# Performance work log

Measured on AMD Instinct MI355X. Metric: run time of the kernel, lower is better.

The kernel has to match this reference:

```python
"""One layer of a hybrid bidirectional encoder (parallel S5 state-space branch + differential-attention branch,
Griffin-style gated merge, Mamba-style SiLU gate paths, T5 relative-position bias, Gemma-3n per-layer inputs),
applied with the same weights to two request groups.

Inputs:
  x_prompt (BATCH, SEQ, D_MODEL), x_sample (DEC_BATCH, DEC_SEQ, D_MODEL)
  p_prompt (DEPTH, BATCH, SEQ, 256), p_sample (DEPTH, DEC_BATCH, DEC_SEQ, 256)
  weights (stacked over DEPTH where per-layer; rel_bias and final_g shared)
Outputs: (y_prompt (BATCH, SEQ, D_MODEL), y_sample (DEC_BATCH, DEC_SEQ, D_MODEL))
"""
import math
import jax, jax.numpy as jnp
from jax import lax
import numpy as np

D_MODEL = 2048
BATCH = 4
SEQ = 4096
DEPTH = 1
DEC_BATCH = 16
DEC_SEQ = 2048

SSM_WIDTH = 1024
SSM_GROUP = 16
SSM_GROUPS = SSM_WIDTH // SSM_GROUP
SSM_STATE = 64
ATT_HEADS = 4
ATT_HEAD_DIM = 128
ATT_V_DIM = 2 * ATT_HEAD_DIM
ATT_QK_WIDTH = ATT_HEADS * 2 * ATT_HEAD_DIM
ATT_WIDTH = ATT_HEADS * ATT_V_DIM
Q_BLOCK = 128
NUM_BUCKETS = 32
MAX_DISTANCE = 128
PLE_DIM = 256
IN_WIDTH = 2 * SSM_WIDTH + 2 * ATT_QK_WIDTH + 2 * ATT_WIDTH + 2 * D_MODEL
EPS = 1e-6


def rmsnorm(x, g):
    xf = x.astype(jnp.float32)
    y = xf * lax.rsqrt(jnp.mean(xf * xf, axis=-1, keepdims=True) + EPS) * g.astype(jnp.float32)
    return y.astype(x.dtype)


def rel_bucket(rel):
    half = NUM_BUCKETS // 2
    max_exact = half // 2
    ret = (rel > 0).astype(jnp.int32) * half
    n = jnp.abs(rel)
    nf = jnp.maximum(n, 1).astype(jnp.float32)
    large = max_exact + (jnp.log(nf / max_exact) / math.log(MAX_DISTANCE / max_exact)
                         * (half - max_exact)).astype(jnp.int32)
    large = jnp.minimum(large, half - 1)
    return ret + jnp.where(n < max_exact, n, large)


def _scan_combine(e1, e2):
    a1r, a1i, b1r, b1i = e1
    a2r, a2i, b2r, b2i = e2
    ar = a1r * a2r - a1i * a2i
    ai = a1r * a2i + a1i * a2r
    br = a2r * b1r - a2i * b1i + b2r
    bi = a2r * b1i + a2i * b1r + b2i
    return ar, ai, br, bi


def s5_direction(u, lam_re, lam_im, log_dt, b_re, b_im, c_re, c_im, reverse):
    lam_re = lam_re.astype(jnp.float32)
    lam_im = lam_im.astype(jnp.float32)
    dt = jnp.exp(log_dt.astype(jnp.float32))[:, None]
    mag = jnp.exp(lam_re * dt)
    ab_re = mag * jnp.cos(lam_im * dt)
    ab_im = mag * jnp.sin(lam_im * dt)
    den = lam_re * lam_re + lam_im * lam_im
    nr = ab_re - 1.0
    ni = ab_im
    k_re = (nr * lam_re + ni * lam_im) / den
    k_im = (ni * lam_re - nr * lam_im) / den
    b_re = b_re.astype(jnp.float32)
    b_im = b_im.astype(jnp.float32)
    bb_re = k_re[..., None] * b_re - k_im[..., None] * b_im
    bb_im = k_re[..., None] * b_im + k_im[..., None] * b_re
    if reverse:
        u = jnp.flip(u, axis=1)
    br = jnp.einsum('blgc,gnc->lbgn', u, bb_re)
    bi = jnp.einsum('blgc,gnc->lbgn', u, bb_im)
    l = u.shape[1]
    ar = jnp.broadcast_to(ab_re, (l, 1) + ab_re.shape)
    ai = jnp.broadcast_to(ab_im, (l, 1) + ab_im.shape)
    _, _, hr, hi = lax.associative_scan(_scan_combine, (ar, ai, br, bi), axis=0)
    y = (jnp.einsum('lbgn,gcn->blgc', hr, c_re.astype(jnp.float32))
         - jnp.einsum('lbgn,gcn->blgc', hi, c_im.astype(jnp.float32)))
    if reverse:
        y = jnp.flip(y, axis=1)
    return y


def diff_attention(q, k, v, rel_bias, lam):
    b, l = q.shape[0], q.shape[1]
    nb = l // Q_BLOCK
    scale = ATT_HEAD_DIM ** -0.5
    qb = q.reshape(b, nb, Q_BLOCK, ATT_HEADS, 2, ATT_HEAD_DIM).swapaxes(0, 1)
    starts = jnp.arange(nb, dtype=jnp.int32) * Q_BLOCK
    kpos = jnp.arange(l, dtype=jnp.int32)
    vf = v.astype(jnp.float32)

    def block(args):
        qi, start = args
        qpos = start + jnp.arange(Q_BLOCK, dtype=jnp.int32)
        bias = rel_bias[rel_bucket(kpos[None, :] - qpos[:, None])].astype(jnp.float32)
        bias = jnp.transpose(bias, (2, 0, 1))
        s = jnp.einsum('bqhcd,bkhcd->bhcqk', qi, k).astype(jnp.float32) * scale + bias[None, :, None]
        pr = jax.nn.softmax(s, axis=-1)
        w = pr[:, :, 0] - lam * pr[:, :, 1]
        return jnp.einsum('bhqk,bkhe->bqhe', w, vf)

    o = lax.map(block, (qb, starts))
    return o.swapaxes(0, 1).reshape(b, l, ATT_HEADS, ATT_V_DIM)


def trunk(x, p, rel_bias, norm_g, w_in, ssm_lambda_re, ssm_lambda_im, ssm_log_dt,
          ssm_b_re, ssm_b_im, ssm_c_re, ssm_c_im, ssm_d, glu_w, glu_b,
          lam_q1, lam_k1, lam_q2, lam_k2, subln_g, w_branch_s, w_branch_a, w_out,
          ple_norm_g, ple_gate_w, ple_proj_w, final_g):
    b, l = x.shape[0], x.shape[1]
    h = x
    sizes = (SSM_WIDTH, SSM_WIDTH, ATT_QK_WIDTH, ATT_QK_WIDTH, ATT_WIDTH, ATT_WIDTH, D_MODEL, D_MODEL)
    cuts = [int(c) for c in np.cumsum(sizes)[:-1]]
    for i in range(DEPTH):
        hn = rmsnorm(h, norm_g[i])
        proj = hn @ w_in[i]
        s_x, s_z, q, k, v, a_z, g_s, g_a = jnp.split(proj, cuts, axis=-1)

        u = s_x.astype(jnp.float32).reshape(b, l, SSM_GROUPS, SSM_GROUP)
        y = (s5_direction(u, ssm_lambda_re[i, 0], ssm_lambda_im[i, 0], ssm_log_dt[i, 0],
                          ssm_b_re[i, 0], ssm_b_im[i, 0], ssm_c_re[i, 0], ssm_c_im[i, 0], False)
             + s5_direction(u, ssm_lambda_re[i, 1], ssm_lambda_im[i, 1], ssm_log_dt[i, 1],
                            ssm_b_re[i, 1], ssm_b_im[i, 1], ssm_c_re[i, 1], ssm_c_im[i, 1], True)
             + ssm_d[i].astype(jnp.float32).reshape(SSM_GROUPS, SSM_GROUP) * u)
        y = jax.nn.gelu(y.reshape(b, l, SSM_WIDTH))
        y = y * jax.nn.sigmoid(y @ glu_w[i].astype(jnp.float32) + glu_b[i].astype(jnp.float32))
        y = (y * jax.nn.silu(s_z.astype(jnp.float32))).astype(x.dtype)
        y_s = y @ w_branch_s[i]

        lam_init = 0.8 - 0.6 * math.exp(-0.3 * i)
        lam = (jnp.exp(jnp.sum(lam_q1[i].astype(jnp.float32) * lam_k1[i].astype(jnp.float32)))
               - jnp.exp(jnp.sum(lam_q2[i].astype(jnp.float32) * lam_k2[i].astype(jnp.float32)))
               + lam_init)
        qh = q.reshape(b, l, ATT_HEADS, 2, ATT_HEAD_DIM)
        kh = k.reshape(b, l, ATT_HEADS, 2, ATT_HEAD_DIM)
        vh = v.reshape(b, l, ATT_HEADS, ATT_V_DIM)
        o = diff_attention(qh, kh, vh, rel_bias, lam)
        o = rmsnorm(o, subln_g[i]) * (1.0 - lam_init)
        o = (o.reshape(b, l, ATT_WIDTH) * jax.nn.silu(a_z.astype(jnp.float32))).astype(x.dtype)
        y_a = o @ w_branch_a[i]

        merged = jax.nn.sigmoid(g_s) * y_s + jax.nn.sigmoid(g_a) * y_a
        h = h + (merged @ w_out[i]).astype(h.dtype)

        gate = jax.nn.sigmoid(rmsnorm(h, ple_norm_g[i]) @ ple_gate_w[i])
        h = h + (gate * (p[i] @ ple_proj_w[i])).astype(h.dtype)
    return rmsnorm(h, final_g)


def setup_inputs(seed: int = 0) -> dict:
    key = jax.random.key(seed)
    ks = jax.random.split(key, 32)
    f32 = jnp.float32
    nrm = lambda k, s, sc: jax.random.normal(k, s, f32) * sc
    n_idx = jnp.arange(SSM_STATE, dtype=f32)
    lam_re = -0.5 + nrm(ks[8], (DEPTH, 2, SSM_GROUPS, SSM_STATE), 0.01)
    lam_im = math.pi * n_idx + nrm(ks[9], (DEPTH, 2, SSM_GROUPS, SSM_STATE), 0.01)
    log_dt = jax.random.uniform(ks[10], (DEPTH, 2, SSM_GROUPS), f32, math.log(1e-3), math.log(1e-1))
    return {
        "x_prompt": nrm(ks[0], (BATCH, SEQ, D_MODEL), 1.0),
        "x_sample": nrm(ks[1], (DEC_BATCH, DEC_SEQ, D_MODEL), 1.0),
        "p_prompt": nrm(ks[2], (DEPTH, BATCH, SEQ, PLE_DIM), 1.0),
        "p_sample": nrm(ks[3], (DEPTH, DEC_BATCH, DEC_SEQ, PLE_DIM), 1.0),
        "rel_bias": nrm(ks[4], (NUM_BUCKETS, ATT_HEADS), 0.5),
        "norm_g": 1.0 + nrm(ks[5], (DEPTH, D_MODEL), 0.02),
        "w_in": nrm(ks[6], (DEPTH, D_MODEL, IN_WIDTH), D_MODEL ** -0.5),
        "ssm_lambda_re": lam_re,
        "ssm_lambda_im": lam_im,
        "ssm_log_dt": log_dt,
        "ssm_b_re": nrm(ks[11], (DEPTH, 2, SSM_GROUPS, SSM_STATE, SSM_GROUP), (2 * SSM_GROUP) ** -0.5),
        "ssm_b_im": nrm(ks[12], (DEPTH, 2, SSM_GROUPS, SSM_STATE, SSM_GROUP), (2 * SSM_GROUP) ** -0.5),
        "ssm_c_re": nrm(ks[13], (DEPTH, 2, SSM_GROUPS, SSM_GROUP, SSM_STATE), (2 * SSM_STATE) ** -0.5),
        "ssm_c_im": nrm(ks[14], (DEPTH, 2, SSM_GROUPS, SSM_GROUP, SSM_STATE), (2 * SSM_STATE) ** -0.5),
        "ssm_d": nrm(ks[15], (DEPTH, SSM_WIDTH), 1.0),
        "glu_w": nrm(ks[16], (DEPTH, SSM_WIDTH, SSM_WIDTH), SSM_WIDTH ** -0.5),
        "glu_b": nrm(ks[17], (DEPTH, SSM_WIDTH), 0.02),
        "lam_q1": nrm(ks[18], (DEPTH, ATT_HEAD_DIM), 0.1),
        "lam_k1": nrm(ks[19], (DEPTH, ATT_HEAD_DIM), 0.1),
        "lam_q2": nrm(ks[20], (DEPTH, ATT_HEAD_DIM), 0.1),
        "lam_k2": nrm(ks[21], (DEPTH, ATT_HEAD_DIM), 0.1),
        "subln_g": 1.0 + nrm(ks[22], (DEPTH, ATT_V_DIM), 0.02),
        "w_branch_s": nrm(ks[23], (DEPTH, SSM_WIDTH, D_MODEL), SSM_WIDTH ** -0.5),
        "w_branch_a": nrm(ks[24], (DEPTH, ATT_WIDTH, D_MODEL), ATT_WIDTH ** -0.5),
        "w_out": nrm(ks[25], (DEPTH, D_MODEL, D_MODEL), D_MODEL ** -0.5),
        "ple_norm_g": 1.0 + nrm(ks[26], (DEPTH, D_MODEL), 0.02),
        "ple_gate_w": nrm(ks[27], (DEPTH, D_MODEL, D_MODEL), D_MODEL ** -0.5),
        "ple_proj_w": nrm(ks[28], (DEPTH, PLE_DIM, D_MODEL), PLE_DIM ** -0.5),
        "final_g": 1.0 + nrm(ks[29], (D_MODEL,), 0.02),
    }


def reference(x_prompt, x_sample, p_prompt, p_sample, rel_bias, norm_g, w_in,
              ssm_lambda_re, ssm_lambda_im, ssm_log_dt, ssm_b_re, ssm_b_im, ssm_c_re, ssm_c_im,
              ssm_d, glu_w, glu_b, lam_q1, lam_k1, lam_q2, lam_k2, subln_g,
              w_branch_s, w_branch_a, w_out, ple_norm_g, ple_gate_w, ple_proj_w, final_g):
    weights = (rel_bias, norm_g, w_in, ssm_lambda_re, ssm_lambda_im, ssm_log_dt,
               ssm_b_re, ssm_b_im, ssm_c_re, ssm_c_im, ssm_d, glu_w, glu_b,
               lam_q1, lam_k1, lam_q2, lam_k2, subln_g, w_branch_s, w_branch_a, w_out,
               ple_norm_g, ple_gate_w, ple_proj_w, final_g)
    y_prompt = trunk(x_prompt, p_prompt, *weights)
    y_sample = trunk(x_sample, p_sample, *weights)
    return (y_prompt, y_sample)
```

## Files before the change

kernel.hip:

```cpp
#include <hip/hip_runtime.h>
#include <hip/hip_cooperative_groups.h>
#include <cstdio>
#include <cstdint>
namespace cg = cooperative_groups;

#define LAS __attribute__((address_space(3)))
typedef unsigned short bf16_t;
typedef short bf16x8 __attribute__((ext_vector_type(8)));
typedef short s16x4 __attribute__((ext_vector_type(4)));
typedef float f32x2 __attribute__((ext_vector_type(2)));
typedef float f32x4 __attribute__((ext_vector_type(4)));
typedef float f32x16 __attribute__((ext_vector_type(16)));
typedef unsigned u32x2 __attribute__((ext_vector_type(2)));
typedef unsigned u32x4 __attribute__((ext_vector_type(4)));

constexpr int T_P = 16384, T_ALL = 49152, DM = 2048, INW = 10240, PLE = 256;
constexpr int COL_SX = 0, COL_SZ = 1024, COL_Q = 2048, COL_K = 3072, COL_V = 4096, COL_AZ = 5120, COL_GS = 6144, COL_GA = 8192;
constexpr int COL_HB = 2048, COL_PP = 4096, COL_H2 = 0;
constexpr float EPS = 1e-6f;
constexpr float LOG2E = 1.4426950408889634f;
constexpr size_t MiB = 1048576;
constexpr size_t WS_P = 0;
constexpr size_t WS_WGLU = 960 * MiB;
constexpr size_t WS_WBS = WS_WGLU + 2 * MiB;
// ... 125 lines not shown
#pragma unroll
                for (int m = 0; m < 4; ++m)
#pragma unroll
                    for (int n = 0; n < 2; ++n) acc[a][b][m][n] = (f32x4){0.f, 0.f, 0.f, 0.f};
        cur = nxt; cA = nA; cB = nB; ++ui;
    }
    PG8_WAIT_V(0);
    if (wr == 0) PG8_BAR;
    PG8_BAR;
#undef PG8_SA
#undef PG8_SB
#undef PG8_STAGE
#undef PG8_LDA
#undef PG8_LDB
#undef PG8_MMA
#undef PG8_WAIT_V
#undef PG8_WAIT_L
#undef PG8_BAR
#undef PG8_SCHED
}
}

typedef f32x4 AccT[2][2][4][2];

struct EpiG1 {
    static constexpr bool PERM = true;
    bf16_t* P; const float* rstd1;
    __device__ __forceinline__ void operator()(const AccT& acc, const pg8::Unit& u, int wr, int wc, int fr, int fq) const {
        const int row0 = u.pm * 256 + wr * 64 + fr, col0 = u.pn * 256 + wc * 32 + 8 * fq;
        const int pn = u.pn; const int mode = (pn >= 24) ? 2 : ((pn >= 4 && pn < 8) || (pn >= 20)) ? 1 : 0;
#pragma unroll
        for (int ai = 0; ai < 2; ++ai)
#pragma unroll
            for (int m = 0; m < 4; ++m) { const int row = row0 + ai * 128 + m * 16; bf16_t* rowp = P + (size_t)row * INW + col0;
#pragma unroll
                for (int bj = 0; bj < 2; ++bj) { float v[8];
#pragma unroll
                    for (int j = 0; j < 4; ++j) { v[j] = acc[ai][bj][m][0][j]; v[4 + j] = acc[ai][bj][m][1][j]; }
                    if (mode == 1) {
#pragma unroll
                        for (int j = 0; j < 8; ++j) v[j] = siluf_(v[j]); }
                    else if (mode == 2) {
#pragma unroll
                        for (int j = 0; j < 8; ++j) v[j] = sigmoidf_(v[j]); }
                    u32x4 w; w.x = cvt_pk_bf16(v[0], v[1]); w.y = cvt_pk_bf16(v[2], v[3]); w.z = cvt_pk_bf16(v[4], v[5]); w.w = cvt_pk_bf16(v[6], v[7]);
                    *(u32x4*)(rowp + bj * 128) = w; } }
    }
};
struct EpiD1 {
    static constexpr bool PERM = true;
    const bf16_t* P; const float* glu_b; bf16_t* Y2;
    __device__ __forceinline__ void operator()(const AccT& acc, const pg8::Unit& u, int wr, int wc, int fr, int fq) const {
        const int row0 = u.pm * 256 + wr * 64 + fr, col0 = u.pn * 256 + wc * 32 + 8 * fq;
        u32x4 pk[2][4][2];
#pragma unroll
        for (int ai = 0; ai < 2; ++ai)
#pragma unroll
            for (int m = 0; m < 4; ++m)
#pragma unroll
                for (int bj = 0; bj < 2; ++bj) { const f32x4 a0 = acc[ai][bj][m][0], a1 = acc[ai][bj][m][1];
                    pk[ai][m][bj].x = cvt_pk_bf16(a0[0], a0[1]); pk[ai][m][bj].y = cvt_pk_bf16(a0[2], a0[3]); pk[ai][m][bj].z = cvt_pk_bf16(a1[0], a1[1]); pk[ai][m][bj].w = cvt_pk_bf16(a1[2], a1[3]); }
        f32x4 b0[2], b1[2];
#pragma unroll
        for (int bj = 0; bj < 2; ++bj) { b0[bj] = *(const f32x4*)(glu_b + col0 + bj * 128); b1[bj] = *(const f32x4*)(glu_b + col0 + bj * 128 + 4); }
        u32x4 yg[2][4][2], sz[2][4][2];
#pragma unroll
        for (int ai = 0; ai < 2; ++ai)
#pragma unroll
            for (int m = 0; m < 4; ++m)
#pragma unroll
                for (int bj = 0; bj < 2; ++bj) { const bf16_t* pr = P + (size_t)(row0 + ai * 128 + m * 16) * INW + col0 + bj * 128;
                    yg[ai][m][bj] = *(const u32x4*)(pr + COL_SX); sz[ai][m][bj] = *(const u32x4*)(pr + COL_SZ); }
#pragma unroll
        for (int ai = 0; ai < 2; ++ai)
#pragma unroll
            for (int m = 0; m < 4; ++m)
#pragma unroll
                for (int bj = 0; bj < 2; ++bj) { const int row = row0 + ai * 128 + m * 16, col = col0 + bj * 128; const u32x4 q = pk[ai][m][bj], g = yg[ai][m][bj], z = sz[ai][m][bj];
                    const f32x4 t0 = (f32x4){bf_lo(q.x), bf_hi(q.x), bf_lo(q.y), bf_hi(q.y)} + b0[bj], t1 = (f32x4){bf_lo(q.z), bf_hi(q.z), bf_lo(q.w), bf_hi(q.w)} + b1[bj]; float v[8];
                    v[0] = bf_lo(g.x) * sigmoidf_(t0[0]) * bf_lo(z.x); v[1] = bf_hi(g.x) * sigmoidf_(t0[1]) * bf_hi(z.x);
                    v[2] = bf_lo(g.y) * sigmoidf_(t0[2]) * bf_lo(z.y); v[3] = bf_hi(g.y) * sigmoidf_(t0[3]) * bf_hi(z.y);
                    v[4] = bf_lo(g.z) * sigmoidf_(t1[0]) * bf_lo(z.z); v[5] = bf_hi(g.z) * sigmoidf_(t1[1]) * bf_hi(z.z);
                    v[6] = bf_lo(g.w) * sigmoidf_(t1[2]) * bf_lo(z.w); v[7] = bf_hi(g.w) * sigmoidf_(t1[3]) * bf_hi(z.w);
                    u32x4 w; w.x = cvt_pk_bf16(v[0], v[1]); w.y = cvt_pk_bf16(v[2], v[3]); w.z = cvt_pk_bf16(v[4], v[5]); w.w = cvt_pk_bf16(v[6], v[7]);
                    *(u32x4*)(Y2 + (size_t)row * 1024 + col) = w; }
    }
};
template <int MODE> struct EpiGate {
    static constexpr bool PERM = true;
    bf16_t* P;
    __device__ __forceinline__ void operator()(const AccT& acc, const pg8::Unit& u, int wr, int wc, int fr, int fq) const {
        const int row0 = u.pm * 256 + wr * 64 + fr, col0 = u.pn * 256 + wc * 32 + 8 * fq;
        u32x4 pk[2][4][2], gs[2][4][2], ga[2][4][2];
        if (MODE == 1) {
#pragma unroll
            for (int ai = 0; ai < 2; ++ai)
#pragma unroll
                for (int m = 0; m < 4; ++m)
#pragma unroll
                    for (int bj = 0; bj < 2; ++bj) { const f32x4 a0 = acc[ai][bj][m][0], a1 = acc[ai][bj][m][1];
                        pk[ai][m][bj].x = cvt_pk_bf16(a0[0], a0[1]); pk[ai][m][bj].y = cvt_pk_bf16(a0[2], a0[3]); pk[ai][m][bj].z = cvt_pk_bf16(a1[0], a1[1]); pk[ai][m][bj].w = cvt_pk_bf16(a1[2], a1[3]); }
        }
        if (MODE != 2) {
#pragma unroll
            for (int ai = 0; ai < 2; ++ai)
#pragma unroll
                for (int m = 0; m < 4; ++m)
#pragma unroll
                    for (int bj = 0; bj < 2; ++bj) { const bf16_t* pr = P + (size_t)(row0 + ai * 128 + m * 16) * INW + col0 + bj * 128;
                        gs[ai][m][bj] = *(const u32x4*)(pr + COL_GS); if (MODE == 1) ga[ai][m][bj] = *(const u32x4*)(pr + COL_GA); }
        }
#pragma unroll
        for (int ai = 0; ai < 2; ++ai)
#pragma unroll
            for (int m = 0; m < 4; ++m)
#pragma unroll
                for (int bj = 0; bj < 2; ++bj) { bf16_t* pr = P + (size_t)(row0 + ai * 128 + m * 16) * INW + col0 + bj * 128; float v[8];
                    if (MODE == 2) { const f32x4 a0 = acc[ai][bj][m][0], a1 = acc[ai][bj][m][1]; v[0] = a0[0]; v[1] = a0[1]; v[2] = a0[2]; v[3] = a0[3]; v[4] = a1[0]; v[5] = a1[1]; v[6] = a1[2]; v[7] = a1[3]; }
                    else if (MODE == 0) { const f32x4 a0 = acc[ai][bj][m][0], a1 = acc[ai][bj][m][1]; const u32x4 g = gs[ai][m][bj];
                        v[0] = bf_lo(g.x) * a0[0]; v[1] = bf_hi(g.x) * a0[1]; v[2] = bf_lo(g.y) * a0[2]; v[3] = bf_hi(g.y) * a0[3];
                        v[4] = bf_lo(g.z) * a1[0]; v[5] = bf_hi(g.z) * a1[1]; v[6] = bf_lo(g.w) * a1[2]; v[7] = bf_hi(g.w) * a1[3]; }
                    else { const u32x4 g = gs[ai][m][bj], h = ga[ai][m][bj], q = pk[ai][m][bj];
                        v[0] = bf_lo(g.x) + bf_lo(h.x) * bf_lo(q.x); v[1] = bf_hi(g.x) + bf_hi(h.x) * bf_hi(q.x); v[2] = bf_lo(g.y) + bf_lo(h.y) * bf_lo(q.y); v[3] = bf_hi(g.y) + bf_hi(h.y) * bf_hi(q.y);
                        v[4] = bf_lo(g.z) + bf_lo(h.z) * bf_lo(q.z); v[5] = bf_hi(g.z) + bf_hi(h.z) * bf_hi(q.z); v[6] = bf_lo(g.w) + bf_lo(h.w) * bf_lo(q.w); v[7] = bf_hi(g.w) + bf_hi(h.w) * bf_hi(q.w); }
                    u32x4 w; w.x = cvt_pk_bf16(v[0], v[1]); w.y = cvt_pk_bf16(v[2], v[3]); w.z = cvt_pk_bf16(v[4], v[5]); w.w = cvt_pk_bf16(v[6], v[7]);
                    *(u32x4*)(pr + (MODE == 2 ? COL_PP : COL_GS)) = w; }
    }
};
struct EpiD3 {
    static constexpr bool PERM = false;
    const float* xp; const float* xs; bf16_t* P; float* ss2;
    __device__ __forceinline__ void operator()(const AccT& acc, const pg8::Unit& u, int wr, int wc, int fr, int fq) const {
        const int row0 = u.pm * 256 + wr * 64 + fr, col0 = u.pn * 256 + wc * 32 + 4 * fq;
        const float* xbase = (u.pm * 256 < T_P) ? xp : xs - (size_t)T_P * DM;
        u32x2 pk[2][4][2][2];
#pragma unroll
        for (int ai = 0; ai < 2; ++ai)
#pragma unroll
            for (int m = 0; m < 4; ++m)
#pragma unroll
                for (int bj = 0; bj < 2; ++bj)
#pragma unroll
                    for (int n = 0; n < 2; ++n) { const f32x4 a = acc[ai][bj][m][n]; pk[ai][m][bj][n].x = cvt_pk_bf16(a[0], a[1]); pk[ai][m][bj][n].y = cvt_pk_bf16(a[2], a[3]); }
        f32x4 xv[2][4][2][2];
#pragma unroll
        for (int ai = 0; ai < 2; ++ai)
#pragma unroll
            for (int m = 0; m < 4; ++m)
#pragma unroll
                for (int bj = 0; bj < 2; ++bj)
#pragma unroll
                    for (int n = 0; n < 2; ++n) xv[ai][m][bj][n] = *(const f32x4*)(xbase + (size_t)(row0 + ai * 128 + m * 16) * DM + col0 + bj * 128 + n * 16);
#pragma unroll
        for (int ai = 0; ai < 2; ++ai)
#pragma unroll
            for (int m = 0; m < 4; ++m) { const int row = row0 + ai * 128 + m * 16; float s = 0.f;
#pragma unroll
                for (int bj = 0; bj < 2; ++bj)
#pragma unroll
                    for (int n = 0; n < 2; ++n) { const int col = col0 + bj * 128 + n * 16; const u32x2 q = pk[ai][m][bj][n];
                        const f32x4 h = xv[ai][m][bj][n] + (f32x4){bf_lo(q.x), bf_hi(q.x), bf_lo(q.y), bf_hi(q.y)};
                        u32x2 w; w.x = cvt_pk_bf16(h[0], h[1]); w.y = cvt_pk_bf16(h[2], h[3]); *(u32x2*)(P + (size_t)row * INW + COL_HB + col) = w;
                        s += (h[0] * h[0] + h[1] * h[1]) + (h[2] * h[2] + h[3] * h[3]); }
                s += __shfl_xor(s, 16); s += __shfl_xor(s, 32);
                if (fq == 0) atomicAdd(ss2 + row, s); }
    }
};
struct EpiD4 {
    static constexpr bool PERM = false;
    bf16_t* P; const float* ss2; float* ss3;
    __device__ __forceinline__ void operator()(const AccT& acc, const pg8::Unit& u, int wr, int wc, int fr, int fq) const {
        const int row0 = u.pm * 256 + wr * 64 + fr, col0 = u.pn * 256 + wc * 32 + 4 * fq;
        u32x2 pk[2][4][2][2];
#pragma unroll
        for (int ai = 0; ai < 2; ++ai)
#pragma unroll
            for (int m = 0; m < 4; ++m)
#pragma unroll
                for (int bj = 0; bj < 2; ++bj)
// ... 54 lines not shown
        for (int r = 0; r < 16; ++r) p0[r] = fmaf(p0[r], C, tb[(r & 3) + 8 * (r >> 2)]);
    }
}
__device__ __forceinline__ void softmax_tile(f32x16& p0, float& m_reg, float& l_reg, float& alpha, int k0, const BiasCtx& B, bf16x8& pa0, bf16x8& pa1) {
    constexpr float C = SCALE * LOG2E;
    const bool farL = (k0 + 31 - B.qlo <= -91), farR = (k0 - (B.qlo + 31) >= 91);
    float mn;
    if (farL || farR) {
        const float cb = farL ? B.cL : B.cR;
        float pmax = p0[0];
#pragma unroll
        for (int r = 1; r < 16; ++r) pmax = fmaxf(pmax, p0[r]);
        { auto rr = __builtin_amdgcn_permlane32_swap(__float_as_uint(pmax), __float_as_uint(pmax), false, false);
          pmax = fmaxf(__uint_as_float(rr[0]), __uint_as_float(rr[1])); }
        pmax = fmaf(pmax, C, cb);
        if (__builtin_expect(__all(pmax - m_reg <= THR2), 1)) { mn = m_reg; alpha = 1.f; }
        else { mn = fmaxf(m_reg, pmax); alpha = __builtin_amdgcn_exp2f(m_reg - mn); m_reg = mn; }
        const float off = cb - mn;
#pragma unroll
        for (int r = 0; r < 16; ++r) p0[r] = __builtin_amdgcn_exp2f(fmaf(p0[r], C, off));
    } else {
        add_bias(p0, k0, B);
        float pmax = p0[0];
#pragma unroll
        for (int r = 1; r < 16; ++r) pmax = fmaxf(pmax, p0[r]);
        { auto rr = __builtin_amdgcn_permlane32_swap(__float_as_uint(pmax), __float_as_uint(pmax), false, false);
          pmax = fmaxf(__uint_as_float(rr[0]), __uint_as_float(rr[1])); }
        if (__builtin_expect(__all(pmax - m_reg <= THR2), 1)) { mn = m_reg; alpha = 1.f; }
        else { mn = fmaxf(m_reg, pmax); alpha = __builtin_amdgcn_exp2f(m_reg - mn); m_reg = mn; }
#pragma unroll
        for (int r = 0; r < 16; ++r) p0[r] = __builtin_amdgcn_exp2f(p0[r] - mn);
    }
    float ps = 0;
#pragma unroll
    for (int r = 0; r < 16; ++r) ps += p0[r];
    { auto rr = __builtin_amdgcn_permlane32_swap(__float_as_uint(ps), __float_as_uint(ps), false, false);
      ps = __uint_as_float(rr[0]) + __uint_as_float(rr[1]); }
    l_reg = l_reg * alpha + ps;
#define PK4(P, BASE, OUT) do { unsigned a0 = cvt_pk_bf16(P[BASE + 0], P[BASE + 1]), a1 = cvt_pk_bf16(P[BASE + 2], P[BASE + 3]);   \
    unsigned b0 = cvt_pk_bf16(P[BASE + 4], P[BASE + 5]), b1 = cvt_pk_bf16(P[BASE + 6], P[BASE + 7]);                              \
    auto r0 = __builtin_amdgcn_permlane32_swap(a0, b0, false, false); auto r1 = __builtin_amdgcn_permlane32_swap(a1, b1, false, false); \
    u32x4 w = {r0[0], r1[0], r0[1], r1[1]}; OUT = *reinterpret_cast<bf16x8*>(&w); } while (0)
    PK4(p0, 0, pa0); PK4(p0, 8, pa1);
#undef PK4
}
__device__ __forceinline__ void qkt(f32x16& p0, const char* Ks, const bf16x8* qr, const int* ko) {
    p0 = f32x16{};
#define KFR(d0) (*reinterpret_cast<const bf16x8*>(Ks + ko[(d0) & 3] + ((d0) >> 2) * 128))
    bf16x8 k0 = KFR(0), k1 = KFR(1);
#pragma unroll
    for (int g = 0; g < 4; ++g) {
        bf16x8 nk0 = k0, nk1 = k1;
        if (g < 3) { nk0 = KFR(2 * g + 2); nk1 = KFR(2 * g + 3); }
        SBAR();
        p0 = __builtin_amdgcn_mfma_f32_32x32x16_bf16(k0, qr[2 * g], p0, 0, 0, 0);
        p0 = __builtin_amdgcn_mfma_f32_32x32x16_bf16(k1, qr[2 * g + 1], p0, 0, 0, 0);
        SBAR();
        k0 = nk0; k1 = nk1;
    }
#undef KFR
}
__device__ __forceinline__ int v_st(int k, int c) { const int kk = (k & ~0xC) | ((k & 4) << 1) | ((k & 8) >> 1); return ((kk >> 3) * 8 + (c >> 5)) * 512 + ((kk & 7) * 32 + (c & 31)) * 2; }
__device__ __forceinline__ int v_rd_base(int lane) { return ((lane & 3) << 3) | (((lane >> 2) & 3) << 6) | (((lane >> 4) & 1) << 5) | (((lane >> 5) & 1) << 8); }
constexpr int v_rd_off(int d0, int ks, int half) { return d0 * 512 + ks * 8192 + half * 4096; }
template <int OFF> __device__ __forceinline__ s16x4 tr_read(int vb) {
    s16x4 r; asm volatile("ds_read_b64_tr_b16 %0, %1 offset:%2" : "=&v"(r) : "v"(vb), "i"(OFF) : "memory"); return r;
}
struct VFrag { s16x4 l0, h0, l1, h1; };
template <int D0> __device__ __forceinline__ VFrag v_read(int vb) {
    VFrag f; f.l0 = tr_read<v_rd_off(D0, 0, 0)>(vb); f.h0 = tr_read<v_rd_off(D0, 0, 1)>(vb); f.l1 = tr_read<v_rd_off(D0, 1, 0)>(vb); f.h1 = tr_read<v_rd_off(D0, 1, 1)>(vb); return f;
}
#define PK(L, H) (bf16x8){L[0], L[1], L[2], L[3], H[0], H[1], H[2], H[3]}
#define PV_STEP(D0, CUR, NXT, WAITN) do { if ((D0) < 7) NXT = v_read<((D0) < 7 ? (D0) + 1 : 7)>(vb); \
    asm volatile("s_waitcnt lgkmcnt(" #WAITN ")" ::: "memory"); SBAR(); \
    o[D0] = __builtin_amdgcn_mfma_f32_32x32x16_bf16(pa0, PK(CUR.l0, CUR.h0), o[D0], 0, 0, 0); \
    o[D0] = __builtin_amdgcn_mfma_f32_32x32x16_bf16(pa1, PK(CUR.l1, CUR.h1), o[D0], 0, 0, 0); SBAR(); } while (0)
__device__ __forceinline__ void pv_all(f32x16* o, int vb, bf16x8 pa0, bf16x8 pa1) {
    asm volatile("s_waitcnt lgkmcnt(0)" ::: "memory");
    VFrag fa = v_read<0>(vb), fb;
    PV_STEP(0, fa, fb, 4); PV_STEP(1, fb, fa, 4); PV_STEP(2, fa, fb, 4); PV_STEP(3, fb, fa, 4);
    PV_STEP(4, fa, fb, 4); PV_STEP(5, fb, fa, 4); PV_STEP(6, fa, fb, 4); PV_STEP(7, fb, fa, 0);
}
#undef PV_STEP
#undef PK

__device__ __forceinline__ void attn_pass(const bf16_t* __restrict__ Qb, const bf16_t* __restrict__ Kh, const bf16_t* __restrict__ Vh,
                                          float* Ob, int seq, char* lds, int mode, float lam, const LAS float* tab, float cL, float cR, int q0) {
    const int tid0 = threadIdx.x, wid = __builtin_amdgcn_readfirstlane(tid0 >> 6);
    char* V_lds = lds + OFF_V; char* K_lds = lds + OFF_K;
    float* wsl = (float*)(lds + OFF_W) + wid * 64; float* li_l = wsl; float* al_l = wsl + 32;
    float m_reg = -1e30f, l_reg = 0; f32x16 o[8] = {};
    struct Stg { bf16x8 vs0, vs1, ks0; } stA, stB;
#define SLOADX(ST, k0) do { const int sr = tq >> 4, sc = (tq & 15) * 8; const bf16_t* vp = Vh + (long)((k0) + sr) * LDK + sc; const bf16_t* kp = Kh + (long)((k0) + sr) * LDK + sc; \
    ST.vs0 = *reinterpret_cast<const bf16x8*>(vp); ST.vs1 = *reinterpret_cast<const bf16x8*>(vp + 128); ST.ks0 = *reinterpret_cast<const bf16x8*>(kp); } while (0)
#define SWRITEX(ST, b) do { const int sr = tq >> 4, sc = (tq & 15) * 8; \
    *(bf16x8*)(V_lds + (b) * SHM_V + v_st(sr, sc)) = ST.vs0; *(bf16x8*)(V_lds + (b) * SHM_V + v_st(sr, sc + 128)) = ST.vs1; \
    *(bf16x8*)(K_lds + (b) * SHM_K + KSWZ(sr, sc * 2)) = ST.ks0; } while (0)
    const int NT = seq / KVBLK;
    bf16x8 qr[8];
    { int tq = tid0; asm volatile("" : "+v"(tq)); SLOADX(stA, 0); SLOADX(stB, KVBLK);
      const int lane = tq & 63, r32 = lane & 31, hi = lane >> 5;
      const bf16_t* Qw = Qb + (long)(wid * QBLK + r32) * LDQ + hi * 8;
#pragma unroll
      for (int d0 = 0; d0 < 8; ++d0) qr[d0] = *reinterpret_cast<const bf16x8*>(Qw + d0 * 16);
      SWRITEX(stA, 0); SWRITEX(stB, 1); if (2 < NT) SLOADX(stA, 2 * KVBLK); }
    asm volatile("" :: "v"(qr[0]), "v"(qr[1]), "v"(qr[2]), "v"(qr[3]), "v"(qr[4]), "v"(qr[5]), "v"(qr[6]), "v"(qr[7]));
    __syncthreads();
    int ko[4];
    { int tq = tid0; asm volatile("" : "+v"(tq)); const int lane = tq & 63, r32 = lane & 31, hi = lane >> 5, rsw = (r32 & 7) << 4;
#pragma unroll
      for (int i = 0; i < 4; ++i) ko[i] = r32 * 256 + ((((i * 16 + hi * 8) * 2)) ^ rsw);
    }
#define TILE_BODY(J, STW, STL) do { \
        int tq = tid0; asm volatile("" : "+v"(tq)); \
        const int lane = tq & 63, r32 = lane & 31, hi = lane >> 5; \
        const int b = (J) & 1; \
        f32x16 p0; float alpha; bf16x8 pa0, pa1; \
        SLOADX(STL, (((J) + 3 < NT) ? (J) + 3 : NT - 1) * KVBLK);     \
        qkt(p0, K_lds + b * SHM_K, qr, ko); \
        BiasCtx B; B.tab = tab; B.cL = cL; B.cR = cR; B.qlo = q0 + wid * QBLK; B.qrow = B.qlo + r32; B.hi = hi; \
        softmax_tile(p0, m_reg, l_reg, alpha, (J) * KVBLK, B, pa0, pa1); \
        if (__any(alpha < 1.f)) { if (hi == 0) al_l[r32] = alpha; asm volatile("s_waitcnt lgkmcnt(0)" ::: "memory"); \
            _Pragma("unroll") for (int r = 0; r < 16; ++r) { const float av = al_l[crow(r, hi)]; \
                _Pragma("unroll") for (int d = 0; d < 8; ++d) o[d][r] *= av; } } \
        pv_all(o, (int)(uintptr_t)V_lds + b * SHM_V + v_rd_base(lane), pa0, pa1); \
        asm volatile("s_waitcnt lgkmcnt(0)" ::: "memory"); __builtin_amdgcn_s_barrier(); asm volatile("" ::: "memory");     \
        SWRITEX(STW, b); } while (0)
#pragma unroll 1
    for (int j = 0; j < NT; j += 2) { TILE_BODY(j, stA, stB); TILE_BODY(j + 1, stB, stA); }
#undef TILE_BODY
    {
        int tq = tid0; asm volatile("" : "+v"(tq));
        const int lane = tq & 63, r32 = lane & 31, hi = lane >> 5;
        if (hi == 0) li_l[r32] = l_reg; asm volatile("s_waitcnt lgkmcnt(0)" ::: "memory");
        float* Ow = Ob + (long)(wid * QBLK + 4 * hi) * LDO + r32;
        if (mode == 0) {
#pragma unroll
            for (int r = 0; r < 16; ++r) { float* a = Ow + ((r & 3) + 8 * (r >> 2)) * LDO; const float rl = __builtin_amdgcn_rcpf(li_l[crow(r, hi)]);
#pragma unroll
                for (int d0 = 0; d0 < 8; ++d0) a[d0 * 32] = o[d0][r] * rl;
                SBAR(); }
        } else {
#pragma unroll
            for (int rg = 0; rg < 2; ++rg) {
                float prev[8][8];
#pragma unroll
                for (int rr = 0; rr < 8; ++rr) { const float* a = Ow + ((rr & 3) + 8 * (2 * rg + (rr >> 2))) * LDO;
#pragma unroll
                    for (int d0 = 0; d0 < 8; ++d0) prev[rr][d0] = a[d0 * 32]; }
#pragma unroll
                for (int rr = 0; rr < 8; ++rr) { const int r = 8 * rg + rr; float* a = Ow + ((rr & 3) + 8 * (2 * rg + (rr >> 2))) * LDO; const float rl = __builtin_amdgcn_rcpf(li_l[crow(r, hi)]);
#pragma unroll
                    for (int d0 = 0; d0 < 8; ++d0) a[d0 * 32] = prev[rr][d0] - lam * (o[d0][r] * rl); }
                SBAR(); }
        }
    }
#undef SLOADX
#undef SWRITEX
}
}

constexpr int SC_BROW = 528;
constexpr int SC_CHAIN_LDS = 16 * SC_BROW;
constexpr int SC_WAVE_LDS = 2 * SC_CHAIN_LDS;
__device__ __forceinline__ void scan_wave(const Params& p, char* ldsw, int tok0, int L, int g, int lane) {
    bf16_t* P = (bf16_t*)(p.ws + WS_P);
    float* YF = (float*)((char*)p.out + DO_YF);
    asm volatile("" : "+v"(lane));
    const int fr = lane & 15, fq = lane >> 4, n = lane;
    const float dsk = p.in[14][g * 16 + fr];
    float ar[2], ai[2]; bf16x8 af[2][8], cf[2][4];
#pragma unroll
    for (int dir = 0; dir < 2; ++dir) {
        const int dg = dir * 64 + g;
        const float lre = p.in[7][dg * 64 + n], lim = p.in[8][dg * 64 + n], dt = expf(p.in[9][dg]);
        const float mag = expf(lre * dt); ar[dir] = mag * cosf(lim * dt); ai[dir] = mag * sinf(lim * dt);
        const float den = lre * lre + lim * lim, nr = ar[dir] - 1.0f, ni = ai[dir];
        const float kre = (nr * lre + ni * lim) / den, kim = (ni * lre - nr * lim) / den;
#pragma unroll
        for (int q = 0; q < 8; ++q) {
            const int nq = 8 * q + (fr >> 1); const float kr = __shfl(kre, nq), ki = __shfl(kim, nq);
            u32x4 w = {0u, 0u, 0u, 0u};
            if (fq < 2) {
                const float* br = p.in[10] + ((size_t)dg * 64 + nq) * 16 + 8 * fq; const float* bi = p.in[11] + ((size_t)dg * 64 + nq) * 16 + 8 * fq;
                const f32x4 r0 = *(const f32x4*)br, r1 = *(const f32x4*)(br + 4), i0 = *(const f32x4*)bi, i1 = *(const f32x4*)(bi + 4);
                f32x4 v0, v1;
                if (fr & 1) { v0 = kr * i0 + ki * r0; v1 = kr * i1 + ki * r1; } else { v0 = kr * r0 - ki * i0; v1 = kr * r1 - ki * i1; }
                w.x = cvt_pk_bf16(v0[0], v0[1]); w.y = cvt_pk_bf16(v0[2], v0[3]); w.z = cvt_pk_bf16(v1[0], v1[1]); w.w = cvt_pk_bf16(v1[2], v1[3]);
            }
            af[dir][q] = *reinterpret_cast<bf16x8*>(&w);
        }
        const float* cre = p.in[12] + ((size_t)dg * 16 + fr) * 64; const float* cim = p.in[13] + ((size_t)dg * 16 + fr) * 64;
#pragma unroll
        for (int s = 0; s < 4; ++s) { u32x4 w; unsigned ww[4];
#pragma unroll
            for (int jj = 0; jj < 4; ++jj) { const int nn = 16 * s + 4 * fq + jj; ww[jj] = cvt_pk_bf16(cre[nn], -cim[nn]); }
            w.x = ww[0]; w.y = ww[1]; w.z = ww[2]; w.w = ww[3]; cf[dir][s] = *reinterpret_cast<bf16x8*>(&w); }
    }
    float hr[2] = {0.f, 0.f}, hi_[2] = {0.f, 0.f};
    const int nblk = L / 16, half = nblk / 2;
    const bf16_t* ubase = P + (size_t)(tok0 + fr) * INW + COL_SX + g * 16 + 8 * (fq & 1);
    u32x4 ureg[2] = {{0u, 0u, 0u, 0u}, {0u, 0u, 0u, 0u}};
    if (fq < 2) { ureg[0] = *(const u32x4*)(ubase); ureg[1] = *(const u32x4*)(ubase + (size_t)((nblk - 1) * 16) * INW); }
    for (int i = 0; i < nblk; ++i) {
// ... 192 lines not shown
        }
    }
#endif
    grid.sync();
#if PH_1
    {
        pg8::Gemm g{XB, DM, WIN, T_ALL, INW, DM}; pg8::StaticOrder S; S.init(T_ALL, INW, G, bx);
        EpiG1 E{P, rstd1};
        pg8::gemm_phase<EpiG1>(ldsl, g, S, E);
    }
#endif
    xcd_barrier(xbar);
#if PH_2
    {
        for (;;) {
            __syncthreads();
            if (tid == 0) *(volatile int*)(lds + LDS_MISC) = (int)atomicAdd(qctr, 1u);
            __syncthreads();
            const int item = __builtin_amdgcn_readfirstlane(*(volatile int*)(lds + LDS_MISC));
            if (item >= 160) break;
            int seq, gq, tok0, L;
            if (item < 32) { seq = item >> 3; gq = item & 7; tok0 = seq * 4096; L = 4096; }
            else { const int it = item - 32; seq = it >> 3; gq = it & 7; tok0 = T_P + seq * 2048; L = 2048; }
            scan_wave(p, (char*)lds + wid * SC_WAVE_LDS, tok0, L, gq * 8 + wid, lane);
        }
        const float lam = __uint_as_float(__builtin_amdgcn_readfirstlane(__float_as_uint(misc[0])));
        for (;;) {
            __syncthreads();
            if (tid == 0) *(volatile int*)(lds + LDS_MISC) = (int)atomicAdd(qctr + 1, 1u);
            __syncthreads();
            const int item = __builtin_amdgcn_readfirstlane(*(volatile int*)(lds + LDS_MISC));
            if (item >= 768) break;
            int b, h, qb, tok0, L;
            if (item < 256) { b = item >> 6; h = (item >> 4) & 3; qb = item & 15; L = 4096; tok0 = b * 4096; }
            else { const int it = item - 256; b = it >> 5; h = (it >> 3) & 3; qb = it & 7; L = 2048; tok0 = T_P + b * 2048; }
            LAS float* tab = (LAS float*)(ldsl + att::OFF_TAB);
            if (tid < 384) tab[tid] = biasw[h * 384 + tid];
            const float cL = __uint_as_float(__builtin_amdgcn_readfirstlane(__float_as_uint(biasw[h * 384 + 0]))), cR = __uint_as_float(__builtin_amdgcn_readfirstlane(__float_as_uint(biasw[h * 384 + 383])));
            const int q0 = qb * 256;
            const bf16_t* Pq = P + (size_t)(tok0 + q0) * INW;
            const bf16_t* Ps = P + (size_t)tok0 * INW;
            float* Ob = OSC + (size_t)(tok0 + q0) * 1024 + h * 256;
#pragma unroll 1
            for (int pass = 0; pass < 2; ++pass) {
                __syncthreads();
                att::attn_pass(Pq + COL_Q + h * 256 + pass * 128, Ps + COL_K + h * 256 + pass * 128, Ps + COL_V + h * 256,
                               Ob, L, (char*)lds, pass, lam, tab, cL, cR, q0);
            }
            __builtin_amdgcn_fence(__ATOMIC_RELEASE, "agent");
            __syncthreads();
            __builtin_amdgcn_fence(__ATOMIC_ACQUIRE, "agent");
            int ln = lane; asm volatile("" : "+v"(ln));
            const f32x4 sg = *(const f32x4*)(p.in[21] + ln * 4);
            for (int rb = wid; rb < 256; rb += 128) {
                f32x4 vv[16]; u32x2 azz[16];
#pragma unroll
                for (int k = 0; k < 16; ++k) { const size_t tok = (size_t)(tok0 + q0 + rb + 8 * k);
                    vv[k] = *(const f32x4*)(OSC + tok * 1024 + h * 256 + ln * 4); azz[k] = *(const u32x2*)(P + tok * INW + COL_AZ + h * 256 + ln * 4); }
#pragma unroll
                for (int k = 0; k < 16; ++k) { const size_t tok = (size_t)(tok0 + q0 + rb + 8 * k); const f32x4 v = vv[k]; const u32x2 az = azz[k];
                    float s = (v[0] * v[0] + v[1] * v[1]) + (v[2] * v[2] + v[3] * v[3]); s = wave_sum(s);
                    const float rs = 0.8f / sqrtf(s * (1.0f / 256.0f) + EPS);
                    u32x2 w; w.x = cvt_pk_bf16(v[0] * rs * sg[0] * bf_lo(az.x), v[1] * rs * sg[1] * bf_hi(az.x));
                    w.y = cvt_pk_bf16(v[2] * rs * sg[2] * bf_lo(az.y), v[3] * rs * sg[3] * bf_hi(az.y));
                    *(u32x2*)(P + tok * INW + COL_Q + h * 256 + ln * 4) = w; }
            }
        }
            for (;;) {
            __syncthreads();
            if (tid == 0) *(volatile int*)(lds + LDS_MISC) = (int)atomicAdd(qctr + 2, 1u);
            __syncthreads();
            const int it = __builtin_amdgcn_readfirstlane(*(volatile int*)(lds + LDS_MISC));
            if (it >= 1632) break;
            float* tile = (float*)lds;
            if (it < 64) transpose_cvt(p.in[15], 1024, 1024, nullptr, WGLU, tile, it, 64);
            else if (it < 192) transpose_cvt(p.in[22], 1024, DM, nullptr, WBS, tile, it - 64, 128);
            else if (it < 320) transpose_cvt(p.in[23], 1024, DM, nullptr, WBA, tile, it - 192, 128);
            else if (it < 576) transpose_cvt(p.in[24], DM, DM, nullptr, WOUT, tile, it - 320, 256);
            else if (it < 832) transpose_cvt(p.in[26], DM, DM, p.in[25], WPG, tile, it - 576, 256);
            else if (it < 864) transpose_cvt(p.in[27], PLE, DM, nullptr, WPP, tile, it - 832, 32);
            else {
                const size_t base = (size_t)(it - 864) * 16384;
#pragma unroll
                for (int k = 0; k < 4; ++k) { const size_t e = base + ((size_t)k * 512 + tid) * 8; const float* src = (e < (size_t)T_P * PLE) ? p.in[2] + e : p.in[3] + (e - (size_t)T_P * PLE);
                    const f32x4 a = *(const f32x4*)src, b = *(const f32x4*)(src + 4);
                    u32x4 w; w.x = cvt_pk_bf16(a[0], a[1]); w.y = cvt_pk_bf16(a[2], a[3]); w.z = cvt_pk_bf16(b[0], b[1]); w.w = cvt_pk_bf16(b[2], b[3]);
                    *(u32x4*)(PB + e) = w; }
            }
        }
    }
#endif
    xcd_barrier(xbar);
#if PH_3
    {
        pg8::Gemm g{P + COL_SX, INW, WGLU, T_ALL, 1024, 1024}; pg8::StaticOrder S; S.init(T_ALL, 1024, G, bx);
        EpiD1 E{P, p.in[16], Y2};
        pg8::gemm_phase<EpiD1>(ldsl, g, S, E);
    }
    {
        pg8::Gemm g{PB, PLE, WPP, T_ALL, DM, PLE}; pg8::StaticOrder S; S.init(T_ALL, DM, G, bx);
        EpiGate<2> E{P};
        pg8::gemm_phase<EpiGate<2>>(ldsl, g, S, E);
    }
#endif
    xcd_barrier(xbar);
#if PH_4
    {
        pg8::Gemm g{Y2, 1024, WBS, T_ALL, DM, 1024}; pg8::StaticOrder S; S.init(T_ALL, DM, G, bx);
        EpiGate<0> E{P};
        pg8::gemm_phase<EpiGate<0>>(ldsl, g, S, E);
    }
    {
        pg8::Gemm g{P + COL_Q, INW, WBA, T_ALL, DM, 1024}; pg8::StaticOrder S; S.init(T_ALL, DM, G, bx);
// ... 58 lines not shown
```

Baseline: 5.474 ms.

## Cut epilogue register pressure, raise MFMA wave priority, shrink attention finalize batches

```diff
diff --git a/kernel.hip b/kernel.hip
--- a/kernel.hip
+++ b/kernel.hip
@@ -201,38 +201,29 @@
     const bf16_t* P; const float* glu_b; bf16_t* Y2;
     __device__ __forceinline__ void operator()(const AccT& acc, const pg8::Unit& u, int wr, int wc, int fr, int fq) const {
         const int row0 = u.pm * 256 + wr * 64 + fr, col0 = u.pn * 256 + wc * 32 + 8 * fq;
-        u32x4 pk[2][4][2];
-#pragma unroll
-        for (int ai = 0; ai < 2; ++ai)
+        f32x4 b0[2], b1[2];
+#pragma unroll
+        for (int bj = 0; bj < 2; ++bj) { b0[bj] = *(const f32x4*)(glu_b + col0 + bj * 128); b1[bj] = *(const f32x4*)(glu_b + col0 + bj * 128 + 4); }
+#pragma unroll
+        for (int ai = 0; ai < 2; ++ai) {
+            u32x4 yg[4][2], sz[4][2];
 #pragma unroll
             for (int m = 0; m < 4; ++m)
 #pragma unroll
-                for (int bj = 0; bj < 2; ++bj) { const f32x4 a0 = acc[ai][bj][m][0], a1 = acc[ai][bj][m][1];
-                    pk[ai][m][bj].x = cvt_pk_bf16(a0[0], a0[1]); pk[ai][m][bj].y = cvt_pk_bf16(a0[2], a0[3]); pk[ai][m][bj].z = cvt_pk_bf16(a1[0], a1[1]); pk[ai][m][bj].w = cvt_pk_bf16(a1[2], a1[3]); }
-        f32x4 b0[2], b1[2];
-#pragma unroll
-        for (int bj = 0; bj < 2; ++bj) { b0[bj] = *(const f32x4*)(glu_b + col0 + bj * 128); b1[bj] = *(const f32x4*)(glu_b + col0 + bj * 128 + 4); }
-        u32x4 yg[2][4][2], sz[2][4][2];
-#pragma unroll
-        for (int ai = 0; ai < 2; ++ai)
+                for (int bj = 0; bj < 2; ++bj) { const bf16_t* pr = P + (size_t)(row0 + ai * 128 + m * 16) * INW + col0 + bj * 128;
+                    yg[m][bj] = *(const u32x4*)(pr + COL_SX); sz[m][bj] = *(const u32x4*)(pr + COL_SZ); }
 #pragma unroll
             for (int m = 0; m < 4; ++m)
 #pragma unroll
-                for (int bj = 0; bj < 2; ++bj) { const bf16_t* pr = P + (size_t)(row0 + ai * 128 + m * 16) * INW + col0 + bj * 128;
-                    yg[ai][m][bj] = *(const u32x4*)(pr + COL_SX); sz[ai][m][bj] = *(const u32x4*)(pr + COL_SZ); }
-#pragma unroll
-        for (int ai = 0; ai < 2; ++ai)
-#pragma unroll
-            for (int m = 0; m < 4; ++m)
-#pragma unroll
-                for (int bj = 0; bj < 2; ++bj) { const int row = row0 + ai * 128 + m * 16, col = col0 + bj * 128; const u32x4 q = pk[ai][m][bj], g = yg[ai][m][bj], z = sz[ai][m][bj];
-                    const f32x4 t0 = (f32x4){bf_lo(q.x), bf_hi(q.x), bf_lo(q.y), bf_hi(q.y)} + b0[bj], t1 = (f32x4){bf_lo(q.z), bf_hi(q.z), bf_lo(q.w), bf_hi(q.w)} + b1[bj]; float v[8];
+                for (int bj = 0; bj < 2; ++bj) { const int row = row0 + ai * 128 + m * 16, col = col0 + bj * 128;
+                    const f32x4 t0 = acc[ai][bj][m][0] + b0[bj], t1 = acc[ai][bj][m][1] + b1[bj]; const u32x4 g = yg[m][bj], z = sz[m][bj]; float v[8];
                     v[0] = bf_lo(g.x) * sigmoidf_(t0[0]) * bf_lo(z.x); v[1] = bf_hi(g.x) * sigmoidf_(t0[1]) * bf_hi(z.x);
                     v[2] = bf_lo(g.y) * sigmoidf_(t0[2]) * bf_lo(z.y); v[3] = bf_hi(g.y) * sigmoidf_(t0[3]) * bf_hi(z.y);
                     v[4] = bf_lo(g.z) * sigmoidf_(t1[0]) * bf_lo(z.z); v[5] = bf_hi(g.z) * sigmoidf_(t1[1]) * bf_hi(z.z);
                     v[6] = bf_lo(g.w) * sigmoidf_(t1[2]) * bf_lo(z.w); v[7] = bf_hi(g.w) * sigmoidf_(t1[3]) * bf_hi(z.w);
                     u32x4 w; w.x = cvt_pk_bf16(v[0], v[1]); w.y = cvt_pk_bf16(v[2], v[3]); w.z = cvt_pk_bf16(v[4], v[5]); w.w = cvt_pk_bf16(v[6], v[7]);
                     *(u32x4*)(Y2 + (size_t)row * 1024 + col) = w; }
+        }
     }
 };
 template <int MODE> struct EpiGate {
@@ -240,40 +231,38 @@
     bf16_t* P;
     __device__ __forceinline__ void operator()(const AccT& acc, const pg8::Unit& u, int wr, int wc, int fr, int fq) const {
         const int row0 = u.pm * 256 + wr * 64 + fr, col0 = u.pn * 256 + wc * 32 + 8 * fq;
-        u32x4 pk[2][4][2], gs[2][4][2], ga[2][4][2];
-        if (MODE == 1) {
+        u32x4 gs[2][4][2];
+        if (MODE == 0) {
 #pragma unroll
             for (int ai = 0; ai < 2; ++ai)
 #pragma unroll
                 for (int m = 0; m < 4; ++m)
 #pragma unroll
-                    for (int bj = 0; bj < 2; ++bj) { const f32x4 a0 = acc[ai][bj][m][0], a1 = acc[ai][bj][m][1];
-                        pk[ai][m][bj].x = cvt_pk_bf16(a0[0], a0[1]); pk[ai][m][bj].y = cvt_pk_bf16(a0[2], a0[3]); pk[ai][m][bj].z = cvt_pk_bf16(a1[0], a1[1]); pk[ai][m][bj].w = cvt_pk_bf16(a1[2], a1[3]); }
-        }
-        if (MODE != 2) {
-#pragma unroll
-            for (int ai = 0; ai < 2; ++ai)
+                    for (int bj = 0; bj < 2; ++bj) gs[ai][m][bj] = *(const u32x4*)(P + (size_t)(row0 + ai * 128 + m * 16) * INW + col0 + bj * 128 + COL_GS);
+        }
+#pragma unroll
+        for (int ai = 0; ai < 2; ++ai) {
+            u32x4 ga[4][2];
+            if (MODE == 1) {
 #pragma unroll
                 for (int m = 0; m < 4; ++m)
 #pragma unroll
                     for (int bj = 0; bj < 2; ++bj) { const bf16_t* pr = P + (size_t)(row0 + ai * 128 + m * 16) * INW + col0 + bj * 128;
-                        gs[ai][m][bj] = *(const u32x4*)(pr + COL_GS); if (MODE == 1) ga[ai][m][bj] = *(const u32x4*)(pr + COL_GA); }
-        }
-#pragma unroll
-        for (int ai = 0; ai < 2; ++ai)
+                        gs[ai][m][bj] = *(const u32x4*)(pr + COL_GS); ga[m][bj] = *(const u32x4*)(pr + COL_GA); }
+            }
 #pragma unroll
             for (int m = 0; m < 4; ++m)
 #pragma unroll
-                for (int bj = 0; bj < 2; ++bj) { bf16_t* pr = P + (size_t)(row0 + ai * 128 + m * 16) * INW + col0 + bj * 128; float v[8];
-                    if (MODE == 2) { const f32x4 a0 = acc[ai][bj][m][0], a1 = acc[ai][bj][m][1]; v[0] = a0[0]; v[1] = a0[1]; v[2] = a0[2]; v[3] = a0[3]; v[4] = a1[0]; v[5] = a1[1]; v[6] = a1[2]; v[7] = a1[3]; }
-                    else if (MODE == 0) { const f32x4 a0 = acc[ai][bj][m][0], a1 = acc[ai][bj][m][1]; const u32x4 g = gs[ai][m][bj];
-                        v[0] = bf_lo(g.x) * a0[0]; v[1] = bf_hi(g.x) * a0[1]; v[2] = bf_lo(g.y) * a0[2]; v[3] = bf_hi(g.y) * a0[3];
+                for (int bj = 0; bj < 2; ++bj) { bf16_t* pr = P + (size_t)(row0 + ai * 128 + m * 16) * INW + col0 + bj * 128; const f32x4 a0 = acc[ai][bj][m][0], a1 = acc[ai][bj][m][1]; float v[8];
+                    if (MODE == 2) { v[0] = a0[0]; v[1] = a0[1]; v[2] = a0[2]; v[3] = a0[3]; v[4] = a1[0]; v[5] = a1[1]; v[6] = a1[2]; v[7] = a1[3]; }
+                    else if (MODE == 0) { const u32x4 g = gs[ai][m][bj]; v[0] = bf_lo(g.x) * a0[0]; v[1] = bf_hi(g.x) * a0[1]; v[2] = bf_lo(g.y) * a0[2]; v[3] = bf_hi(g.y) * a0[3];
                         v[4] = bf_lo(g.z) * a1[0]; v[5] = bf_hi(g.z) * a1[1]; v[6] = bf_lo(g.w) * a1[2]; v[7] = bf_hi(g.w) * a1[3]; }
-                    else { const u32x4 g = gs[ai][m][bj], h = ga[ai][m][bj], q = pk[ai][m][bj];
-                        v[0] = bf_lo(g.x) + bf_lo(h.x) * bf_lo(q.x); v[1] = bf_hi(g.x) + bf_hi(h.x) * bf_hi(q.x); v[2] = bf_lo(g.y) + bf_lo(h.y) * bf_lo(q.y); v[3] = bf_hi(g.y) + bf_hi(h.y) * bf_hi(q.y);
-                        v[4] = bf_lo(g.z) + bf_lo(h.z) * bf_lo(q.z); v[5] = bf_hi(g.z) + bf_hi(h.z) * bf_hi(q.z); v[6] = bf_lo(g.w) + bf_lo(h.w) * bf_lo(q.w); v[7] = bf_hi(g.w) + bf_hi(h.w) * bf_hi(q.w); }
+                    else { const u32x4 g = gs[ai][m][bj], h = ga[m][bj];
+                        v[0] = bf_lo(g.x) + bf_lo(h.x) * a0[0]; v[1] = bf_hi(g.x) + bf_hi(h.x) * a0[1]; v[2] = bf_lo(g.y) + bf_lo(h.y) * a0[2]; v[3] = bf_hi(g.y) + bf_hi(h.y) * a0[3];
+                        v[4] = bf_lo(g.z) + bf_lo(h.z) * a1[0]; v[5] = bf_hi(g.z) + bf_hi(h.z) * a1[1]; v[6] = bf_lo(g.w) + bf_lo(h.w) * a1[2]; v[7] = bf_hi(g.w) + bf_hi(h.w) * a1[3]; }
                     u32x4 w; w.x = cvt_pk_bf16(v[0], v[1]); w.y = cvt_pk_bf16(v[2], v[3]); w.z = cvt_pk_bf16(v[4], v[5]); w.w = cvt_pk_bf16(v[6], v[7]);
                     *(u32x4*)(pr + (MODE == 2 ? COL_PP : COL_GS)) = w; }
+        }
     }
 };
 struct EpiD3 {
@@ -434,10 +423,10 @@
     for (int g = 0; g < 4; ++g) {
         bf16x8 nk0 = k0, nk1 = k1;
         if (g < 3) { nk0 = KFR(2 * g + 2); nk1 = KFR(2 * g + 3); }
-        SBAR();
+        SBAR(); __builtin_amdgcn_s_setprio(1);
         p0 = __builtin_amdgcn_mfma_f32_32x32x16_bf16(k0, qr[2 * g], p0, 0, 0, 0);
         p0 = __builtin_amdgcn_mfma_f32_32x32x16_bf16(k1, qr[2 * g + 1], p0, 0, 0, 0);
-        SBAR();
+        __builtin_amdgcn_s_setprio(0); SBAR();
         k0 = nk0; k1 = nk1;
     }
 #undef KFR
@@ -454,9 +443,9 @@
 }
 #define PK(L, H) (bf16x8){L[0], L[1], L[2], L[3], H[0], H[1], H[2], H[3]}
 #define PV_STEP(D0, CUR, NXT, WAITN) do { if ((D0) < 7) NXT = v_read<((D0) < 7 ? (D0) + 1 : 7)>(vb); \
-    asm volatile("s_waitcnt lgkmcnt(" #WAITN ")" ::: "memory"); SBAR(); \
+    asm volatile("s_waitcnt lgkmcnt(" #WAITN ")" ::: "memory"); SBAR(); __builtin_amdgcn_s_setprio(1); \
     o[D0] = __builtin_amdgcn_mfma_f32_32x32x16_bf16(pa0, PK(CUR.l0, CUR.h0), o[D0], 0, 0, 0); \
-    o[D0] = __builtin_amdgcn_mfma_f32_32x32x16_bf16(pa1, PK(CUR.l1, CUR.h1), o[D0], 0, 0, 0); SBAR(); } while (0)
+    o[D0] = __builtin_amdgcn_mfma_f32_32x32x16_bf16(pa1, PK(CUR.l1, CUR.h1), o[D0], 0, 0, 0); __builtin_amdgcn_s_setprio(0); SBAR(); } while (0)
 __device__ __forceinline__ void pv_all(f32x16* o, int vb, bf16x8 pa0, bf16x8 pa1) {
     asm volatile("s_waitcnt lgkmcnt(0)" ::: "memory");
     VFrag fa = v_read<0>(vb), fb;
@@ -524,14 +513,14 @@
                 SBAR(); }
         } else {
 #pragma unroll
-            for (int rg = 0; rg < 2; ++rg) {
-                float prev[8][8];
-#pragma unroll
-                for (int rr = 0; rr < 8; ++rr) { const float* a = Ow + ((rr & 3) + 8 * (2 * rg + (rr >> 2))) * LDO;
+            for (int rg = 0; rg < 4; ++rg) {
+                float prev[4][8];
+#pragma unroll
+                for (int rr = 0; rr < 4; ++rr) { const float* a = Ow + (rr + 8 * rg) * LDO;
 #pragma unroll
                     for (int d0 = 0; d0 < 8; ++d0) prev[rr][d0] = a[d0 * 32]; }
 #pragma unroll
-                for (int rr = 0; rr < 8; ++rr) { const int r = 8 * rg + rr; float* a = Ow + ((rr & 3) + 8 * (2 * rg + (rr >> 2))) * LDO; const float rl = __builtin_amdgcn_rcpf(li_l[crow(r, hi)]);
+                for (int rr = 0; rr < 4; ++rr) { const int r = 4 * rg + rr; float* a = Ow + (rr + 8 * rg) * LDO; const float rl = __builtin_amdgcn_rcpf(li_l[crow(r, hi)]);
 #pragma unroll
                     for (int d0 = 0; d0 < 8; ++d0) a[d0 * 32] = prev[rr][d0] - lam * (o[d0][r] * rl); }
                 SBAR(); }
@@ -830,13 +819,13 @@
             __builtin_amdgcn_fence(__ATOMIC_ACQUIRE, "agent");
             int ln = lane; asm volatile("" : "+v"(ln));
             const f32x4 sg = *(const f32x4*)(p.in[21] + ln * 4);
-            for (int rb = wid; rb < 256; rb += 128) {
-                f32x4 vv[16]; u32x2 azz[16];
-#pragma unroll
-                for (int k = 0; k < 16; ++k) { const size_t tok = (size_t)(tok0 + q0 + rb + 8 * k);
+            for (int rb = wid; rb < 256; rb += 64) {
+                f32x4 vv[8]; u32x2 azz[8];
+#pragma unroll
+                for (int k = 0; k < 8; ++k) { const size_t tok = (size_t)(tok0 + q0 + rb + 8 * k);
                     vv[k] = *(const f32x4*)(OSC + tok * 1024 + h * 256 + ln * 4); azz[k] = *(const u32x2*)(P + tok * INW + COL_AZ + h * 256 + ln * 4); }
 #pragma unroll
-                for (int k = 0; k < 16; ++k) { const size_t tok = (size_t)(tok0 + q0 + rb + 8 * k); const f32x4 v = vv[k]; const u32x2 az = azz[k];
+                for (int k = 0; k < 8; ++k) { const size_t tok = (size_t)(tok0 + q0 + rb + 8 * k); const f32x4 v = vv[k]; const u32x2 az = azz[k];
                     float s = (v[0] * v[0] + v[1] * v[1]) + (v[2] * v[2] + v[3] * v[3]); s = wave_sum(s);
                     const float rs = 0.8f / sqrtf(s * (1.0f / 256.0f) + EPS);
                     u32x2 w; w.x = cvt_pk_bf16(v[0] * rs * sg[0] * bf_lo(az.x), v[1] * rs * sg[1] * bf_hi(az.x));
```

New measurement: 5.388 ms. About the same (-1.6%).
